# Performance work log

Hardware: AMD Instinct MI355X
Metric: run time of the kernel (lower is better)

## Reference

```python
"""Two-layer hybrid autoregressive decoder trunk (interleaved + parallel mixers, macaron SwiGLU channel mixer).

Layer 0 (even): x += 1/2 SwiGLU(RMSNorm(x));
  x += W_out [ SWA-GQA(q,k,v) | MultiScalePool(p) ],  [q|k|v|p] = RMSNorm(x) @ W_in
  (sliding-window 128 grouped-query attention with per-head sinks, ALiBi, QK-norm;
   causal trailing-window mean pooling over 2/4/8/16 positions minus the token);
  x += 1/2 SwiGLU(RMSNorm(x)).
Layer 1 (odd):  x += 1/2 SwiGLU(RMSNorm(x)); x += RWKV7TimeMix(RMSNorm(x)); x += 1/2 SwiGLU(RMSNorm(x)).

Input  x: (BATCH, SEQ, D_MODEL) float32.
Output  : (BATCH, SEQ, D_MODEL).
"""
import jax, jax.numpy as jnp
from jax import lax

D_MODEL = 1024
BATCH = 8
SEQ = 8192
DEPTH = 2

HEAD_DIM = 64
N_Q_HEADS = 8
N_KV_HEADS = 2
GQA_GROUPS = N_Q_HEADS // N_KV_HEADS
WINDOW = 128
BLOCK = 128
ATTN_WIDTH = N_Q_HEADS * HEAD_DIM
KV_WIDTH = N_KV_HEADS * HEAD_DIM
POOL_WINDOWS = (2, 4, 8, 16)
N_POOL_GROUPS = len(POOL_WINDOWS)
POOL_WIDTH = D_MODEL - ATTN_WIDTH
POOL_GROUP = POOL_WIDTH // N_POOL_GROUPS
AB_IN_WIDTH = ATTN_WIDTH + 2 * KV_WIDTH + POOL_WIDTH
AB_OUT_WIDTH = ATTN_WIDTH + POOL_WIDTH
RWKV_HEAD = 64
RWKV_HEADS = D_MODEL // RWKV_HEAD
DECAY_LORA = 64
AAA_LORA = 64
GATE_LORA = 128
N_SHIFT_MIX = 6
D_FF = 2816
N_A_LAYERS = (DEPTH + 1) // 2
N_C_LAYERS = DEPTH // 2
RMS_EPS = 1e-6
GN_EPS = 64e-5


def rms_norm(x, gain):
    xf = x.astype(jnp.float32)
    y = xf * lax.rsqrt(jnp.mean(xf * xf, axis=-1, keepdims=True) + RMS_EPS)
    return (y * gain.astype(jnp.float32)).astype(x.dtype)


def swiglu(h, w_gate, w_up, w_down):
    return (jax.nn.silu(h @ w_gate) * (h @ w_up)) @ w_down


def alibi_slopes():
    return 2.0 ** (-8.0 * jnp.arange(1, N_Q_HEADS + 1, dtype=jnp.float32) / N_Q_HEADS)


def sliding_window_attention(q, k, v, sinks):
    b, t = q.shape[:2]
    nb = t // BLOCK
    qb = q.reshape(b, nb, BLOCK, N_KV_HEADS, GQA_GROUPS, HEAD_DIM).astype(jnp.float32)

    def band(z):
        zb = z.reshape(b, nb, BLOCK, N_KV_HEADS, HEAD_DIM)
        prev = jnp.concatenate([jnp.zeros_like(zb[:, :1]), zb[:, :-1]], axis=1)
        return jnp.concatenate([prev, zb], axis=2).astype(jnp.float32)

    kb, vb = band(k), band(v)
    qi = jnp.arange(BLOCK)[:, None]
    kj = jnp.arange(2 * BLOCK)[None, :]
    dist = qi - kj + BLOCK
    key_pos = jnp.arange(nb)[:, None, None] * BLOCK + kj[None] - BLOCK
    valid = (dist >= 0) & (dist < WINDOW) & (key_pos >= 0)
    slopes = alibi_slopes().reshape(N_KV_HEADS, GQA_GROUPS)[None, :, :, None, None, None]
    scores = jnp.einsum('bnqhgd,bnkhd->bhgnqk', qb, kb) * (HEAD_DIM ** -0.5)
    scores = jnp.where(valid, scores - slopes * dist.astype(jnp.float32), -jnp.inf)
    sink = sinks.astype(jnp.float32).reshape(1, N_KV_HEADS, GQA_GROUPS, 1, 1, 1)
    m = jnp.maximum(jnp.max(scores, axis=-1, keepdims=True), sink)
    p = jnp.exp(scores - m)
    denom = jnp.sum(p, axis=-1, keepdims=True) + jnp.exp(sink - m)
    out = jnp.einsum('bhgnqk,bnkhd->bnqhgd', p / denom, vb)
    return out.reshape(b, t, ATTN_WIDTH)


def multiscale_pool(p, pool_w, pool_scale):
    b, t, _ = p.shape
    pf = p.astype(jnp.float32)
    count = jnp.arange(1, t + 1, dtype=jnp.float32)[None, :, None]
    outs = []
    for gi, w in enumerate(POOL_WINDOWS):
        pg = pf[..., gi * POOL_GROUP:(gi + 1) * POOL_GROUP]
        cs = jnp.cumsum(pg, axis=1)
        lag = jnp.concatenate([jnp.zeros_like(cs[:, :w]), cs[:, :-w]], axis=1)
        mean = (cs - lag) / jnp.minimum(count, float(w))
        outs.append(jnp.einsum('btc,cd->btd', mean - pg, pool_w[gi].astype(jnp.float32)))
    return (jnp.concatenate(outs, axis=-1) * pool_scale.astype(jnp.float32)).astype(p.dtype)


def mixer_ab(h, w_in, q_norm, k_norm, sinks, pool_w, pool_scale, w_out):
    b, t, _ = h.shape
    z = h @ w_in
    q = z[..., :ATTN_WIDTH].reshape(b, t, N_Q_HEADS, HEAD_DIM)
    k = z[..., ATTN_WIDTH:ATTN_WIDTH + KV_WIDTH].reshape(b, t, N_KV_HEADS, HEAD_DIM)
    v = z[..., ATTN_WIDTH + KV_WIDTH:ATTN_WIDTH + 2 * KV_WIDTH].reshape(b, t, N_KV_HEADS, HEAD_DIM)
    p = z[..., ATTN_WIDTH + 2 * KV_WIDTH:]
    q = rms_norm(q, q_norm)
    k = rms_norm(k, k_norm)
    o_attn = sliding_window_attention(q, k, v, sinks).astype(h.dtype)
    o_pool = multiscale_pool(p, pool_w, pool_scale)
    return jnp.concatenate([o_attn, o_pool], axis=-1) @ w_out


def wkv7_scan(r, w, k, v, a, bvec):
    bsz, t, nh, n = r.shape

    def step(S, inp):
        r_t, w_t, k_t, v_t, a_t, b_t = inp
        sa = jnp.einsum('bhij,bhj->bhi', S, a_t)
        S = S * w_t[:, :, None, :] + sa[..., None] * b_t[:, :, None, :] + v_t[..., None] * k_t[:, :, None, :]
        return S, jnp.einsum('bhij,bhj->bhi', S, r_t)

    S0 = jnp.zeros((bsz, nh, n, n), jnp.float32)
    xs = tuple(jnp.swapaxes(z, 0, 1) for z in (r, w, k, v, a, bvec))
    _, y = lax.scan(step, S0, xs)
    return jnp.swapaxes(y, 0, 1)


def rwkv7_time_mix(h, mu, w_r, w_k, w_v, w0, w1, w2, a0, a1, a2, g1, g2,
                   k_k, k_a, r_k, lnx_w, lnx_b, w_o):
    b, t, d = h.shape
    xx = jnp.concatenate([jnp.zeros_like(h[:, :1]), h[:, :-1]], axis=1) - h
    xr, xw, xk, xv, xa, xg = (h + xx * mu[i] for i in range(N_SHIFT_MIX))
    r = xr @ w_r
    k = xk @ w_k
    v = xv @ w_v
    w = -jax.nn.softplus(-(w0 + jnp.tanh(xw @ w1) @ w2)) - 0.5
    a = jax.nn.sigmoid(a0 + (xa @ a1) @ a2)
    g = jax.nn.sigmoid(xg @ g1) @ g2

    def heads(z):
        return z.reshape(b, t, RWKV_HEADS, RWKV_HEAD).astype(jnp.float32)

    kk = heads(k * k_k)
    kk = kk * lax.rsqrt(jnp.maximum(jnp.sum(kk * kk, axis=-1, keepdims=True), 1e-24))
    k = k * (1 + (a - 1) * k_a)
    r_h, k_h, v_h, a_h = heads(r), heads(k), heads(v), heads(a)
    decay = jnp.exp(-jnp.exp(heads(w)))
    y = wkv7_scan(r_h, decay, k_h, v_h, -kk, kk * a_h)
    mean = jnp.mean(y, axis=-1, keepdims=True)
    var = jnp.mean(jnp.square(y - mean), axis=-1, keepdims=True)
    y = ((y - mean) * lax.rsqrt(var + GN_EPS)).reshape(b, t, d)
    y = y * lnx_w.astype(jnp.float32) + lnx_b.astype(jnp.float32)
    bonus = jnp.sum(r_h * k_h * r_k.astype(jnp.float32), axis=-1, keepdims=True) * v_h
    y = y + bonus.reshape(b, t, d)
    return (y * g.astype(jnp.float32)).astype(h.dtype) @ w_o


def setup_inputs(seed: int = 0) -> dict:
    key = jax.random.key(seed)
    ks = iter(jax.random.split(key, 40))
    f32 = jnp.float32

    def nrm(shape, scale):
        return jax.random.normal(next(ks), shape, f32) * scale

    def gain(shape):
        return 1.0 + nrm(shape, 0.02)

    def unif(shape, lo, hi):
        return jax.random.uniform(next(ks), shape, f32, lo, hi)

    D, F, NA, NC = D_MODEL, D_FF, N_A_LAYERS, N_C_LAYERS
    return {
        "x": nrm((BATCH, SEQ, D), 1.0),
        "ffn_norm": gain((DEPTH, 2, D)),
        "ffn_w_gate": nrm((DEPTH, 2, D, F), D ** -0.5),
        "ffn_w_up": nrm((DEPTH, 2, D, F), D ** -0.5),
        "ffn_w_down": nrm((DEPTH, 2, F, D), F ** -0.5),
        "ab_norm": gain((NA, D)),
        "ab_w_in": nrm((NA, D, AB_IN_WIDTH), D ** -0.5),
        "q_norm": gain((NA, HEAD_DIM)),
        "k_norm": gain((NA, HEAD_DIM)),
        "attn_sinks": nrm((NA, N_Q_HEADS), 1.0),
        "pool_w": nrm((NA, N_POOL_GROUPS, POOL_GROUP, POOL_GROUP), POOL_GROUP ** -0.5),
        "pool_scale": 0.5 + nrm((NA, POOL_WIDTH), 0.05),
        "ab_w_out": nrm((NA, AB_OUT_WIDTH, D), AB_OUT_WIDTH ** -0.5),
        "c_norm": gain((NC, D)),
        "c_mu": unif((NC, N_SHIFT_MIX, D), 0.0, 1.0),
        "c_w_r": nrm((NC, D, D), D ** -0.5),
        "c_w_k": nrm((NC, D, D), D ** -0.5),
        "c_w_v": nrm((NC, D, D), D ** -0.5),
        "c_w0": unif((NC, D), -5.0, 1.0),
        "c_w1": nrm((NC, D, DECAY_LORA), D ** -0.5),
        "c_w2": nrm((NC, DECAY_LORA, D), 0.1 * DECAY_LORA ** -0.5),
        "c_a0": nrm((NC, D), 0.1),
        "c_a1": nrm((NC, D, AAA_LORA), D ** -0.5),
        "c_a2": nrm((NC, AAA_LORA, D), 0.1 * AAA_LORA ** -0.5),
        "c_g1": nrm((NC, D, GATE_LORA), D ** -0.5),
        "c_g2": nrm((NC, GATE_LORA, D), GATE_LORA ** -0.5),
        "c_k_k": 0.85 + nrm((NC, D), 0.02),
        "c_k_a": 1.0 + nrm((NC, D), 0.02),
        "c_r_k": nrm((NC, RWKV_HEADS, RWKV_HEAD), 0.1),
        "c_lnx_w": gain((NC, D)),
        "c_lnx_b": nrm((NC, D), 0.02),
        "c_w_o": nrm((NC, D, D), D ** -0.5),
    }


def reference(x, ffn_norm, ffn_w_gate, ffn_w_up, ffn_w_down,
              ab_norm, ab_w_in, q_norm, k_norm, attn_sinks, pool_w, pool_scale, ab_w_out,
              c_norm, c_mu, c_w_r, c_w_k, c_w_v, c_w0, c_w1, c_w2, c_a0, c_a1, c_a2,
              c_g1, c_g2, c_k_k, c_k_a, c_r_k, c_lnx_w, c_lnx_b, c_w_o):
    for layer in range(DEPTH):
        x = x + 0.5 * swiglu(rms_norm(x, ffn_norm[layer, 0]), ffn_w_gate[layer, 0],
                             ffn_w_up[layer, 0], ffn_w_down[layer, 0])
        j = layer // 2
        if layer % 2 == 0:
            x = x + mixer_ab(rms_norm(x, ab_norm[j]), ab_w_in[j], q_norm[j], k_norm[j],
                             attn_sinks[j], pool_w[j], pool_scale[j], ab_w_out[j])
        else:
            x = x + rwkv7_time_mix(rms_norm(x, c_norm[j]), c_mu[j], c_w_r[j], c_w_k[j], c_w_v[j],
                                   c_w0[j], c_w1[j], c_w2[j], c_a0[j], c_a1[j], c_a2[j],
                                   c_g1[j], c_g2[j], c_k_k[j], c_k_a[j], c_r_k[j],
                                   c_lnx_w[j], c_lnx_b[j], c_w_o[j])
        x = x + 0.5 * swiglu(rms_norm(x, ffn_norm[layer, 1]), ffn_w_gate[layer, 1],
                             ffn_w_up[layer, 1], ffn_w_down[layer, 1])
    return x
```

## Files before the change

kernel.hip:

```cpp
#include <hip/hip_runtime.h>
#include <hip/hip_cooperative_groups.h>
#include <cstdio>
#include <cstdint>
namespace cg = cooperative_groups;

#ifndef MK_N_LAUNCHES
#define MK_N_LAUNCHES 1
#endif

#define LAS __attribute__((address_space(3)))
typedef unsigned short bf16_t;
typedef short bf16x8 __attribute__((ext_vector_type(8)));
typedef short s16x4 __attribute__((ext_vector_type(4)));
typedef float f32x4 __attribute__((ext_vector_type(4)));
typedef float f32x2 __attribute__((ext_vector_type(2)));
typedef float f32x16 __attribute__((ext_vector_type(16)));
typedef unsigned u32x4 __attribute__((ext_vector_type(4)));
typedef unsigned u32x2 __attribute__((ext_vector_type(2)));
typedef __bf16 bf16x2_t __attribute__((ext_vector_type(2)));

constexpr int BATCH = 8, T = 8192, D = 1024, M = BATCH * T, FF = 2816;
constexpr int ZP = 1280;
constexpr int NW = 8, NTHR = 512;
constexpr float RMS_EPS = 1e-6f, GN_EPS = 64e-5f;

constexpr size_t MiB = 1u << 20;
constexpr size_t E_FFN_GU = (size_t)2 * FF * D, E_FFN_D = (size_t)D * FF, E_FFN = E_FFN_GU + E_FFN_D;
constexpr size_t WS_W = 1 * MiB;
constexpr size_t WO_FFN = 0;
constexpr size_t WO_ABIN = 4 * E_FFN, WO_ABOUT = WO_ABIN + (size_t)ZP * D;
constexpr size_t WO_C1 = WO_ABOUT + (size_t)D * D, WO_C1L = WO_C1 + (size_t)3072 * D, WO_C2 = WO_C1 + (size_t)3328 * 2048, WO_CO = WO_C2 + (size_t)3072 * 256, WO_END = WO_CO + (size_t)D * D;
static_assert(WS_W + WO_END * 2 <= 89 * MiB, "weights fit");
constexpr size_t WS_H = 89 * MiB;
constexpr size_t WS_U = 218 * MiB;
constexpr size_t WS_G = WS_U;
constexpr size_t WS_Z = WS_U, WS_O = WS_U + 160 * MiB;
constexpr size_t WS_R = WS_U, WS_K = WS_U + 128 * MiB, WS_V = WS_U + 256 * MiB, WS_E = WS_U + 384 * MiB, WS_A = WS_U + 512 * MiB, WS_Y = WS_U + 640 * MiB;
constexpr size_t WS_L = WS_U + 768 * MiB, WS_RK = WS_L + 32 * MiB, WS_END = WS_RK + 4 * MiB;
static_assert(WS_END <= 1024 * MiB, "workspace map");
constexpr int LDS_BYTES = 147456;

__device__ __forceinline__ unsigned cvt_pk_bf16(float lo, float hi) { f32x2 v = {lo, hi}; bf16x2_t b = __builtin_convertvector(v, bf16x2_t); return __builtin_bit_cast(unsigned, b); }
__device__ __forceinline__ float bf_lo(unsigned u) { return __uint_as_float(u << 16); }
__device__ __forceinline__ float bf_hi(unsigned u) { return __uint_as_float(u & 0xffff0000u); }
__device__ __forceinline__ bf16_t f2bf(float f) { return (bf16_t)(cvt_pk_bf16(f, 0.f) & 0xffffu); }
__device__ __forceinline__ void unpack8(const u32x4 w, float* f) { f[0] = bf_lo(w.x); f[1] = bf_hi(w.x); f[2] = bf_lo(w.y); f[3] = bf_hi(w.y); f[4] = bf_lo(w.z); f[5] = bf_hi(w.z); f[6] = bf_lo(w.w); f[7] = bf_hi(w.w); }
__device__ __forceinline__ u32x4 pack8(const float* f) { u32x4 w; w.x = cvt_pk_bf16(f[0], f[1]); w.y = cvt_pk_bf16(f[2], f[3]); w.z = cvt_pk_bf16(f[4], f[5]); w.w = cvt_pk_bf16(f[6], f[7]); return w; }
__device__ __forceinline__ float fast_exp(float x) { return __builtin_amdgcn_exp2f(x * 1.44269504089f); }
__device__ __forceinline__ float fast_rcp(float x) { return __builtin_amdgcn_rcpf(x); }
__device__ __forceinline__ float sigmoidf_(float x) { return fast_rcp(1.f + fast_exp(-x)); }
__device__ __forceinline__ float wave_sum(float v) {
#pragma unroll
    for (int o = 1; o < 64; o <<= 1) v += __shfl_xor(v, o);
    return v;
}
template <int CTRL> __device__ __forceinline__ float dpp_f(float x) { return __int_as_float(__builtin_amdgcn_update_dpp(0, __float_as_int(x), CTRL, 0xf, 0xf, false)); }
__device__ __forceinline__ float allreduce8(float x) {
    x += dpp_f<0xB1>(x);
    x += dpp_f<0x4E>(x);
    x += dpp_f<0x141>(x);
    return x;
}

__device__ __forceinline__ float allreduce16(float x) {
    x += dpp_f<0xB1>(x); x += dpp_f<0x4E>(x); x += dpp_f<0x141>(x); x += dpp_f<0x140>(x);
    return x;
}

namespace pg8 {
constexpr int BM = 256, BK = 64, HALF = 128, HTB = HALF * BK * 2, STAGE_BYTES = 8 * HTB, NXCD = 8, WGM = 8;
__host__ __device__ __forceinline__ int lds_byte(int r, int c) { const int st = (r >> 4) * 2 + (c >> 5), rr = r & 15, cc = c & 31, ob = rr * 64 + cc * 2; return st * 1024 + (ob ^ (((ob >> 9) & 1) << 5)); }
__host__ __device__ __forceinline__ void stage_rc(int b, int& R, int& C) { const int st = b / 1024, sb = b % 1024, swz = sb ^ (((sb >> 9) & 1) << 5); R = (st >> 1) * 16 + swz / 64; C = (st & 1) * 32 + (swz % 64) / 2; }
__host__ __device__ __forceinline__ int perm32(int rho) { const int n = rho >> 4, i = rho & 15; return 8 * (i >> 2) + 4 * n + (i & 3); }

struct Unit { int pm, pn; };
struct Gemm { const bf16_t* A; const bf16_t* Bt; int M, N, K, lda, padrows; size_t agrp; };

struct StaticOrder {
    int nM, nN, nwg, G, c, rev, pmo;
    __host__ __device__ void init(int M_, int N_, int G_, int c_, int rev_ = 0, int pmo_ = 0) { nM = M_ / BM; nN = N_ / BM; nwg = nM * nN; G = G_; c = c_; rev = rev_; pmo = pmo_; }
    __host__ __device__ bool next(int i, Unit& u) const {
        const long L = (long)i * G + c; if (L >= nwg) return false;
        int wgid = (int)L; { const int q = nwg / NXCD, r = nwg % NXCD, xcd = wgid % NXCD, off = wgid / NXCD; wgid = (xcd < r ? xcd * (q + 1) : r * (q + 1) + (xcd - r) * q) + off; }
        const int nig = WGM * nN, gid = wgid / nig, fm = gid * WGM, gsz = (nM - fm) < WGM ? (nM - fm) : WGM;
        u.pm = fm + ((wgid % nig) % gsz); u.pn = (wgid % nig) / gsz; if (rev) u.pm = nM - 1 - u.pm; u.pm += pmo; return true;
    }
};

template <class Epi, bool ALIGN_EPI>
__device__ __forceinline__ void gemm_phase(LAS unsigned char* lds, const int tid, const Gemm g, const StaticOrder& S, const Epi& E) {
    const int wid = __builtin_amdgcn_readfirstlane(tid >> 6), lane = tid & 63, wr = wid >> 2, wc = wid & 3, fr = lane & 15, fq = lane >> 4;
    int K = g.K, lda = g.lda; asm volatile("" : "+s"(K), "+s"(lda));
    const int nt = K / BK;
    unsigned voffA[2], voffB[2];
#pragma unroll
    for (int i = 0; i < 2; ++i) { int R, C; stage_rc(tid * 16 + i * 8192, R, C); const int Rb = Epi::PERM ? ((R & ~31) + perm32(R & 31)) : R;
        voffA[i] = (unsigned)(R * lda + C) * 2u; voffB[i] = (unsigned)(Rb * K + C) * 2u; }
    const size_t kstep = (size_t)(BK * 2);
    const size_t hstepA = (size_t)HALF * lda * 2, hstepB = (size_t)HALF * K * 2;
    const unsigned ldsw = (unsigned)wid * 1024u;
    const int aoff = lds_byte(wr * 64 + fr, fq * 8), boff = lds_byte(wc * 32 + fr, fq * 8);
#define PG8_AOFF(pm, pn) ((size_t)((size_t)(pm) * 256 + (size_t)((pm) >> 5) * g.padrows) * (size_t)lda * 2 + (size_t)((pn) >> 2) * g.agrp)
#define PG8_SA(b, h) (((b) * 2 + (h)) * HTB)
#define PG8_SB(b, h) ((4 + (b) * 2 + (h)) * HTB)
#define PG8_STAGE(bufoff, gbase, voff) do { _Pragma("unroll") for (int _i = 0; _i < 2; ++_i) \
        __builtin_amdgcn_global_load_lds((const unsigned*)((const char*)(gbase) + (voff)[_i]), (LAS unsigned*)(lds + (bufoff) + ldsw + _i * 8192), 16, 0, 0); } while (0)
#define PG8_LDA(dst, b, h) do { _Pragma("unroll") for (int m = 0; m < 4; ++m) _Pragma("unroll") for (int k = 0; k < 2; ++k) dst[m][k] = *(const LAS bf16x8*)(lds + PG8_SA(b, h) + aoff + m * 2048 + k * 1024); } while (0)
#define PG8_LDB(dst, b, h) do { _Pragma("unroll") for (int n = 0; n < 2; ++n) _Pragma("unroll") for (int k = 0; k < 2; ++k) dst[n][k] = *(const LAS bf16x8*)(lds + PG8_SB(b, h) + boff + n * 2048 + k * 1024); } while (0)
#define PG8_MMA(ai, bj, At, Bt) do { __builtin_amdgcn_s_setprio(1); _Pragma("unroll") for (int m = 0; m < 4; ++m) _Pragma("unroll") for (int n = 0; n < 2; ++n) _Pragma("unroll") for (int k = 0; k < 2; ++k) \
        acc[ai][bj][m][n] = __builtin_amdgcn_mfma_f32_16x16x32_bf16(Bt[n][k], At[m][k], acc[ai][bj][m][n], 0, 0, 0); __builtin_amdgcn_s_setprio(0); } while (0)
#define PG8_WAIT_V(n) asm volatile("s_waitcnt vmcnt(" #n ")" ::: "memory")
#define PG8_WAIT_L(n) asm volatile("s_waitcnt lgkmcnt(" #n ")" ::: "memory")
#define PG8_BAR __builtin_amdgcn_s_barrier()
#define PG8_SCHED __builtin_amdgcn_sched_barrier(0)
    Unit cur, nxt; int ui = 0;
    if (!S.next(0, cur)) return;
    f32x4 acc[2][2][4][2];
#pragma unroll
    for (int a = 0; a < 2; ++a)
#pragma unroll
        for (int b = 0; b < 2; ++b)
#pragma unroll
            for (int m = 0; m < 4; ++m)
#pragma unroll
                for (int n = 0; n < 2; ++n) acc[a][b][m][n] = (f32x4){0.f, 0.f, 0.f, 0.f};
    bf16x8 At[4][2], B0[2][2], B1[2][2];
    const char* cA = (const char*)g.A + PG8_AOFF(cur.pm, cur.pn); const char* cB = (const char*)g.Bt + (size_t)cur.pn * 2 * hstepB;
    PG8_STAGE(PG8_SB(0, 0), cB, voffB); PG8_STAGE(PG8_SB(0, 1), cB + hstepB, voffB); PG8_STAGE(PG8_SA(0, 0), cA, voffA); PG8_STAGE(PG8_SA(0, 1), cA + hstepA, voffA);
    if (wr == 1) PG8_BAR;
    PG8_WAIT_V(2); PG8_BAR;
    PG8_STAGE(PG8_SB(1, 0), cB + kstep, voffB); PG8_STAGE(PG8_SA(1, 0), cA + kstep, voffA); PG8_STAGE(PG8_SB(1, 1), cB + hstepB + kstep, voffB);
    PG8_WAIT_V(6); PG8_BAR;
    for (;;) {
        const bool has_next = S.next(ui + 1, nxt);
        const char* nA = has_next ? (const char*)g.A + PG8_AOFF(nxt.pm, nxt.pn) : cA; const char* nB = has_next ? (const char*)g.Bt + (size_t)nxt.pn * 2 * hstepB : cB;
        for (int t = 0; t < nt; t += 2) {
            const bool last = (t == nt - 2);
            const char* a1 = cA + (size_t)(t + 1) * kstep;
            const char* a2 = last ? nA : cA + (size_t)(t + 2) * kstep; const char* b2 = last ? nB : cB + (size_t)(t + 2) * kstep;
            const char* a3 = a2 + kstep; const char* b3 = b2 + kstep;
            PG8_LDB(B0, 0, 0); PG8_LDB(B1, 0, 1); PG8_SCHED; PG8_LDA(At, 0, 0); PG8_STAGE(PG8_SA(1, 1), a1 + hstepA, voffA);
            PG8_WAIT_V(8); PG8_WAIT_L(0); PG8_BAR; PG8_MMA(0, 0, At, B0); PG8_MMA(0, 1, At, B1); PG8_BAR; PG8_SCHED;
            PG8_LDA(At, 0, 1); PG8_STAGE(PG8_SB(0, 0), b2, voffB); PG8_STAGE(PG8_SB(0, 1), b2 + hstepB, voffB); PG8_STAGE(PG8_SA(0, 0), a2, voffA);
            PG8_WAIT_V(8); PG8_WAIT_L(0); PG8_BAR; PG8_MMA(1, 0, At, B0); PG8_MMA(1, 1, At, B1); PG8_BAR; PG8_SCHED;
            PG8_LDB(B0, 1, 0); PG8_LDB(B1, 1, 1); PG8_SCHED; PG8_LDA(At, 1, 0); PG8_STAGE(PG8_SA(0, 1), a2 + hstepA, voffA);
            PG8_WAIT_V(8); PG8_WAIT_L(0); PG8_BAR; PG8_MMA(0, 0, At, B0); PG8_MMA(0, 1, At, B1); PG8_BAR; PG8_SCHED;
            PG8_LDA(At, 1, 1); PG8_STAGE(PG8_SB(1, 0), b3, voffB); PG8_STAGE(PG8_SB(1, 1), b3 + hstepB, voffB); PG8_STAGE(PG8_SA(1, 0), a3, voffA);
            PG8_WAIT_V(8); PG8_WAIT_L(0); PG8_BAR; PG8_MMA(1, 0, At, B0); PG8_MMA(1, 1, At, B1); PG8_BAR; PG8_SCHED;
        }
        if constexpr (ALIGN_EPI) { if (wr == 0) PG8_BAR; }
        { int t2 = tid; asm volatile("" : "+v"(t2));
          const int w2 = __builtin_amdgcn_readfirstlane(t2 >> 6), l2 = t2 & 63; E(acc, cur, w2 >> 2, w2 & 3, l2 & 15, l2 >> 4); }
        if (!has_next) break;
#pragma unroll
        for (int a = 0; a < 2; ++a)
#pragma unroll
            for (int b = 0; b < 2; ++b)
#pragma unroll
                for (int m = 0; m < 4; ++m)
#pragma unroll
                    for (int n = 0; n < 2; ++n) acc[a][b][m][n] = (f32x4){0.f, 0.f, 0.f, 0.f};
        cur = nxt; cA = nA; cB = nB; ++ui;
        if constexpr (ALIGN_EPI) { if (wr == 1) PG8_BAR; }
    }
    PG8_WAIT_V(0);
    if constexpr (!ALIGN_EPI) { if (wr == 0) PG8_BAR; }
    PG8_BAR;
#undef PG8_AOFF
// ... 284 lines not shown
            {
                float f[32]; float ss = 0.f;
#pragma unroll
                for (int s = 0; s < 4; ++s) unpack8(*(const u32x4*)(Z + tok * ZP + hq * 64 + 16 * s + 8 * h), f + 8 * s);
#pragma unroll
                for (int q = 0; q < 32; ++q) ss += f[q] * f[q];
                ss += __shfl_xor(ss, 32);
                const float rstd = rsqrtf(ss * (1.f / 64.f) + RMS_EPS) * 0.125f;
#pragma unroll
                for (int s = 0; s < 4; ++s) { float t8[8];
#pragma unroll
                    for (int j = 0; j < 8; ++j) t8[j] = f[8 * s + j] * rstd * qn[16 * s + 8 * h + j];
                    qf[s] = __builtin_bit_cast(bf16x8, pack8(t8)); }
            }
            const int kb0 = q0 >> 5;
            f32x16 S[5];
#pragma unroll
            for (int kbi = 0; kbi < 5; ++kbi) {
                f32x16 acc;
#pragma unroll
                for (int i = 0; i < 16; ++i) acc[i] = 0.f;
#pragma unroll
                for (int s = 0; s < 4; ++s) {
                    const bf16x8 kf = *(const LAS bf16x8*)(Ks + (32 * (kb0 + kbi) + r) * KS_STRIDE + 16 * s + 8 * h);
                    acc = __builtin_amdgcn_mfma_f32_32x32x16_bf16(kf, qf[s], acc, 0, 0, 0);
                }
                S[kbi] = acc;
            }
            float mx = -INFINITY;
#pragma unroll
            for (int kbi = 0; kbi < 5; ++kbi)
#pragma unroll
                for (int i = 0; i < 16; ++i) {
                    const int kj = 32 * (kb0 + kbi) + (i & 3) + 8 * (i >> 2) + 4 * h;
                    const int dist = tq + 128 - kj;
                    const bool valid = (dist >= 0) && (dist < 128) && (nb * 128 + kj - 128 >= 0);
                    const float sc = valid ? S[kbi][i] - slope * (float)dist : -INFINITY;
                    S[kbi][i] = sc; mx = fmaxf(mx, sc);
                }
            mx = fmaxf(mx, __shfl_xor(mx, 32));
            mx = fmaxf(mx, sink);
            float den = 0.f;
#pragma unroll
            for (int kbi = 0; kbi < 5; ++kbi)
#pragma unroll
                for (int i = 0; i < 16; ++i) { const float p = fast_exp(S[kbi][i] - mx); S[kbi][i] = p; den += p; }
            den += __shfl_xor(den, 32);
            den += fast_exp(sink - mx);
            const float inv = 1.f / den;
            f32x16 Oa[2];
#pragma unroll
            for (int db = 0; db < 2; ++db)
#pragma unroll
                for (int i = 0; i < 16; ++i) Oa[db][i] = 0.f;
#pragma unroll
            for (int kbi = 0; kbi < 5; ++kbi)
#pragma unroll
                for (int s2 = 0; s2 < 2; ++s2) {
                    u32x4 pw;
                    pw.x = cvt_pk_bf16(S[kbi][8 * s2 + 0], S[kbi][8 * s2 + 1]); pw.y = cvt_pk_bf16(S[kbi][8 * s2 + 2], S[kbi][8 * s2 + 3]);
                    pw.z = cvt_pk_bf16(S[kbi][8 * s2 + 4], S[kbi][8 * s2 + 5]); pw.w = cvt_pk_bf16(S[kbi][8 * s2 + 6], S[kbi][8 * s2 + 7]);
                    const bf16x8 pf = __builtin_bit_cast(bf16x8, pw);
#pragma unroll
                    for (int db = 0; db < 2; ++db) {
                        const LAS bf16_t* vp = Vt + (32 * db + r) * VT_STRIDE + 32 * (kb0 + kbi) + 16 * s2 + 4 * h;
                        const s16x4 lo = *(const LAS s16x4*)vp, hi = *(const LAS s16x4*)(vp + 8);
                        const bf16x8 vf = __builtin_shufflevector(lo, hi, 0, 1, 2, 3, 4, 5, 6, 7);
                        Oa[db] = __builtin_amdgcn_mfma_f32_32x32x16_bf16(vf, pf, Oa[db], 0, 0, 0);
                    }
                }
            bf16_t* orow = O + tok * D + hq * 64;
#pragma unroll
            for (int db = 0; db < 2; ++db)
#pragma unroll
                for (int q = 0; q < 4; ++q) {
                    u32x2 w; w.x = cvt_pk_bf16(Oa[db][4 * q] * inv, Oa[db][4 * q + 1] * inv); w.y = cvt_pk_bf16(Oa[db][4 * q + 2] * inv, Oa[db][4 * q + 3] * inv);
                    *(u32x2*)(orow + 32 * db + 8 * q + 4 * h) = w;
                }
        }
    }
}
__device__ __forceinline__ void pool_phase(unsigned char* ws, int gtid, int NT) {
    const bf16_t* Z = (const bf16_t*)(ws + WS_Z); bf16_t* O = (bf16_t*)(ws + WS_O);
    for (int idx = gtid; idx < M * 64; idx += NT) {
        const int cc = idx & 63, m = idx >> 6, t = m & (T - 1), w = 2 << (cc >> 4);
        const int cnt = (t + 1 < w) ? t + 1 : w;
        float sum[8], cur[8];
        const bf16_t* p = Z + (size_t)m * ZP + 768 + cc * 8;
        unpack8(*(const u32x4*)p, cur);
#pragma unroll
        for (int j = 0; j < 8; ++j) sum[j] = cur[j];
        for (int s = 1; s < cnt; ++s) { float f[8]; unpack8(*(const u32x4*)(p - (size_t)s * ZP), f);
#pragma unroll
            for (int j = 0; j < 8; ++j) sum[j] += f[j]; }
        const float ic = 1.f / (float)cnt;
#pragma unroll
        for (int j = 0; j < 8; ++j) sum[j] = sum[j] * ic - cur[j];
        *(u32x4*)(O + (size_t)m * D + 512 + cc * 8) = pack8(sum);
    }
}

constexpr int SC_TB = 32, SC_STEP = 352;
__device__ __forceinline__ void scan_prep(ArgsP ap, unsigned char* ws, LAS float* buf, int b, int hh, int half, int t0, int p) {
    const int ts = p >> 3, c8 = p & 7;
    const size_t off = ((size_t)b * T + t0 + ts) * D + hh * 64 + c8 * 8;
    float r[8], k[8], v[8], e[8], aa[8];
    unpack8(*(const u32x4*)((const bf16_t*)(ws + WS_R) + off), r);
    unpack8(*(const u32x4*)((const bf16_t*)(ws + WS_K) + off), k);
    unpack8(*(const u32x4*)((const bf16_t*)(ws + WS_V) + off), v);
    unpack8(*(const u32x4*)((const bf16_t*)(ws + WS_E) + off), e);
    unpack8(*(const u32x4*)((const bf16_t*)(ws + WS_A) + off), aa);
    const float* kkp = ap->in[26] + hh * 64 + c8 * 8; const float* kap = ap->in[27] + hh * 64 + c8 * 8; const float* rkp = ap->in[28] + hh * 64 + c8 * 8;
    float kk[8]; float ss = 0.f, rk = 0.f;
#pragma unroll
    for (int j = 0; j < 8; ++j) { kk[j] = k[j] * kkp[j]; ss += kk[j] * kk[j]; k[j] = k[j] * (1.f + (aa[j] - 1.f) * kap[j]); rk += r[j] * k[j] * rkp[j]; }
    ss = allreduce8(ss); rk = allreduce8(rk);
    const float inv = rsqrtf(fmaxf(ss, 1e-24f));
    LAS float* d = buf + ts * SC_STEP + c8 * 40;
#pragma unroll
    for (int j = 0; j < 8; ++j) { const float kn = kk[j] * inv; const int o = (j >> 2) * 20 + (j & 3); d[o] = fast_exp(-e[j]); d[o + 4] = -kn; d[o + 8] = kn * aa[j]; d[o + 12] = k[j]; d[o + 16] = r[j]; }
    if ((c8 >> 2) == half) {
#pragma unroll
        for (int j = 0; j < 8; ++j) buf[ts * SC_STEP + 320 + (c8 & 3) * 8 + j] = v[j]; }
    if (half == 0 && c8 == 0) ((float*)(ws + WS_RK))[((size_t)b * T + t0 + ts) * 16 + hh] = rk;
}
__device__ __forceinline__ void scan_phase(ArgsP ap, unsigned char* ws, LAS unsigned char* lds, const int tid, int G, int bid) {
    const int wave = __builtin_amdgcn_readfirstlane(tid >> 6), lane = tid & 63;
    LAS float* bufs = (LAS float*)lds;
    bf16_t* Y = (bf16_t*)(ws + WS_Y);
    for (int unit = bid; unit < BATCH * 16 * 2; unit += G) {
        const int b = unit >> 5, hh = (unit >> 1) & 15, half = unit & 1;
        __syncthreads();
        if (wave >= 4) scan_prep(ap, ws, bufs, b, hh, half, 0, tid - 256);
        __syncthreads();
        f32x2 S0a = {0.f, 0.f}, S0b = {0.f, 0.f}, S1a = {0.f, 0.f}, S1b = {0.f, 0.f};
        const int cg = lane & 15, il = wave * 8 + 2 * (lane >> 4);
        for (int blk = 0; blk < T / SC_TB; ++blk) {
            LAS float* cur = bufs + (blk & 1) * (SC_TB * SC_STEP);
            if (wave >= 4) { if (blk + 1 < T / SC_TB) scan_prep(ap, ws, bufs + ((blk + 1) & 1) * (SC_TB * SC_STEP), b, hh, half, (blk + 1) * SC_TB, tid - 256); }
            else {
                bf16_t* yp = Y + ((size_t)b * T + blk * SC_TB) * D + hh * 64 + half * 32 + il;
#define V_LO(q) __builtin_shufflevector(q, q, 0, 1)
#define V_HI(q) __builtin_shufflevector(q, q, 2, 3)
#define SC_LOAD(X, ts_) { const LAS f32x4* p_ = (const LAS f32x4*)(cur + (ts_) * SC_STEP + cg * 20); \
                    X##d = p_[0]; X##a = p_[1]; X##b = p_[2]; X##k = p_[3]; X##r = p_[4]; X##v = *(const LAS f32x2*)(cur + (ts_) * SC_STEP + 320 + il); }
#define SC_STEP_DO(X, ts_) { \
                    const f32x2 t0 = S0a * V_LO(X##a) + S0b * V_HI(X##a), t1 = S1a * V_LO(X##a) + S1b * V_HI(X##a); \
                    const float sa0 = allreduce16(t0.x + t0.y), sa1 = allreduce16(t1.x + t1.y); \
                    S0a = S0a * V_LO(X##d) + sa0 * V_LO(X##b) + X##v.x * V_LO(X##k); S0b = S0b * V_HI(X##d) + sa0 * V_HI(X##b) + X##v.x * V_HI(X##k); \
                    S1a = S1a * V_LO(X##d) + sa1 * V_LO(X##b) + X##v.y * V_LO(X##k); S1b = S1b * V_HI(X##d) + sa1 * V_HI(X##b) + X##v.y * V_HI(X##k); \
                    const f32x2 q0 = S0a * V_LO(X##r) + S0b * V_HI(X##r), q1 = S1a * V_LO(X##r) + S1b * V_HI(X##r); \
                    const float y0 = allreduce16(q0.x + q0.y), y1 = allreduce16(q1.x + q1.y); \
                    if (cg == 0) *(unsigned*)(yp + (size_t)(ts_) * D) = cvt_pk_bf16(y0, y1); }
                f32x4 Ad, Aa, Ab, Ak, Ar; f32x2 Av;
                f32x4 Bd, Ba, Bb, Bk, Br; f32x2 Bv;
                SC_LOAD(A, 0)
#pragma unroll
                for (int ts = 0; ts < SC_TB; ts += 2) {
                    SC_LOAD(B, ts + 1)
                    SC_STEP_DO(A, ts)
                    if (ts + 2 < SC_TB) SC_LOAD(A, ts + 2)
                    SC_STEP_DO(B, ts + 1)
                }
#undef SC_LOAD
#undef SC_STEP_DO
#undef V_LO
#undef V_HI
            }
            __syncthreads();
        }
    }
}
__device__ __forceinline__ void prepa_phase(ArgsP ap, unsigned char* ws, int gtid, int NT) {
    const bf16_t* R = (const bf16_t*)(ws + WS_R); const bf16_t* K = (const bf16_t*)(ws + WS_K); const bf16_t* A = (const bf16_t*)(ws + WS_A);
    float* RK = (float*)(ws + WS_RK); float* NRM = (float*)(ws + WS_L);
    for (int idx = gtid; idx < M * 128; idx += NT) {
        const int ch = idx & 127, m = idx >> 7; const size_t off = (size_t)m * D + ch * 8;
        float r[8], k[8], aa[8];
        unpack8(*(const u32x4*)(R + off), r); unpack8(*(const u32x4*)(K + off), k); unpack8(*(const u32x4*)(A + off), aa);
        const float* kkp = ap->in[26] + ch * 8; const float* kap = ap->in[27] + ch * 8; const float* rkp = ap->in[28] + ch * 8;
        float ss = 0.f, rk = 0.f;
// ... 166 lines not shown
        unpack8(*(const u32x4*)(Y + off), y); unpack8(*(const u32x4*)(V + off), v); unpack8(*(const u32x4*)(Gt + off), g);
        float s = 0.f;
#pragma unroll
        for (int j = 0; j < 8; ++j) s += y[j];
        const float mean = allreduce8(s) * (1.f / 64.f);
        float q = 0.f;
#pragma unroll
        for (int j = 0; j < 8; ++j) { y[j] -= mean; q += y[j] * y[j]; }
        const float rstd = rsqrtf(allreduce8(q) * (1.f / 64.f) + GN_EPS);
        const float rk = RK[(size_t)m * 16 + (ch >> 3)];
        float o[8];
#pragma unroll
        for (int j = 0; j < 8; ++j) o[j] = (y[j] * rstd * lw[ch * 8 + j] + lb[ch * 8 + j] + rk * v[j]) * g[j];
#ifdef DBG_SANITIZE
#pragma unroll
        for (int j = 0; j < 8; ++j) if (!(fabsf(o[j]) < 1e30f)) o[j] = 0.f;
#endif
        *(u32x4*)(Zo + off) = pack8(o);
    }
}

#define XB_TMO      128
#define XB_XCNT(j)  (256  + 64 * (j))
#define XB_XSUB(j)  (1280 + 64 * (j))
#define XB_XGEN(j)  (2304 + 64 * (j))
#define XB_TOP      3328
#define XB_TOPGEN   3392
#define XCD_BAR_WORDS 3456
#define XB_SPIN_CAP (1u << 22)
__device__ __forceinline__ unsigned xb_ld(unsigned* p)              { return __hip_atomic_load(p, __ATOMIC_RELAXED, __HIP_MEMORY_SCOPE_AGENT); }
__device__ __forceinline__ unsigned xb_add(unsigned* p, unsigned v) { return __hip_atomic_fetch_add(p, v, __ATOMIC_RELAXED, __HIP_MEMORY_SCOPE_AGENT); }
__device__ __forceinline__ unsigned xb_xcc_id() { return (unsigned)__builtin_amdgcn_s_getreg((3 << 11) | 20) & 0xFu; }
#define XB_SPIN(cond, bar) do { unsigned _sp = 0; while (cond) { __builtin_amdgcn_s_sleep(1); \
    if ((++_sp & 255u) == 0u) { if (xb_ld(&(bar)[XB_TMO])) break; if (_sp > XB_SPIN_CAP) { atomicAdd(&(bar)[XB_TMO], 1u); break; } } } } while (0)
struct XcdBarrier { unsigned* bar; unsigned x; volatile LAS unsigned* st; };
__device__ __forceinline__ XcdBarrier xcd_barrier_post(unsigned* bar, volatile LAS unsigned* st) {
    XcdBarrier b; b.bar = bar; b.x = xb_xcc_id(); b.st = st;
    if (threadIdx.x == 0) (void)xb_add(&bar[XB_XCNT(b.x)], 1u);
    return b;
}
__device__ __forceinline__ void xcd_barrier_complete(unsigned* bar, unsigned x, unsigned& nloc, unsigned& nx) {
    const unsigned G = gridDim.x * gridDim.y * gridDim.z;
    unsigned sum, cnt, mine, sp = 0u;
    for (;;) {
        sum = 0u; cnt = 0u; mine = 0u;
#pragma unroll
        for (unsigned j = 0; j < 16; ++j) { const unsigned c = xb_ld(&bar[XB_XCNT(j)]); sum += c; cnt += (c > 0u) ? 1u : 0u; mine = (j == x) ? c : mine; }
        if (sum == G) break;
        __builtin_amdgcn_s_sleep(1);
        if ((++sp & 255u) == 0u) { if (xb_ld(&bar[XB_TMO])) break; if (sp > XB_SPIN_CAP) { atomicAdd(&bar[XB_TMO], 1u); break; } }
    }
    nloc = mine > 0u ? mine : 1u; nx = cnt > 0u ? cnt : 1u;
}
__device__ __forceinline__ void xcd_barrier(const XcdBarrier& b) {
    asm volatile("s_waitcnt vmcnt(0)" ::: "memory");
    __syncthreads();
    if (threadIdx.x == 0) {
        unsigned* bar = b.bar;
        __builtin_amdgcn_s_waitcnt(0);
        unsigned nloc = b.st[0], nx = b.st[1];
        if (nloc == 0u) { xcd_barrier_complete(bar, b.x, nloc, nx); b.st[0] = nloc; b.st[1] = nx; }
        const unsigned old = xb_add(&bar[XB_XSUB(b.x)], 1u);
        const unsigned gen = old / nloc;
        if (old + 1u == (gen + 1u) * nloc) {
            __builtin_amdgcn_fence(__ATOMIC_RELEASE, "agent");
            asm volatile("s_waitcnt vmcnt(0)" ::: "memory");
            const unsigned og = xb_add(&bar[XB_TOP], 1u);
            const unsigned tg = og / nx;
            if (og + 1u == (tg + 1u) * nx) xb_add(&bar[XB_TOPGEN], 1u);
            else XB_SPIN(xb_ld(&bar[XB_TOPGEN]) == tg, bar);
            __builtin_amdgcn_fence(__ATOMIC_ACQUIRE, "agent");
            xb_add(&bar[XB_XGEN(b.x)], 1u);
            asm volatile("s_waitcnt vmcnt(0)" ::: "memory");
        } else {
            XB_SPIN(xb_ld(&bar[XB_XGEN(b.x)]) == gen, bar);
            __builtin_amdgcn_fence(__ATOMIC_ACQUIRE, "agent");
            asm volatile("s_waitcnt vmcnt(0)" ::: "memory");
        }
    }
    __syncthreads();
}

enum PhaseKind { PK_PRO = 0, PK_NORM, PK_UP, PK_DOWN, PK_ABIN, PK_ATTN, PK_ABOUT, PK_G1, PK_G2, PK_SCAN, PK_POST, PK_COUT, PK_PREPA, PK_G1L };
#ifndef FFN_SPLIT
#define FFN_SPLIT 2
#endif
constexpr int NS = FFN_SPLIT, N_PHASES = 16 + 8 * NS;
__device__ __forceinline__ int ffn_code(int f, int p) { return ((p & 1) ? PK_DOWN : PK_UP) | ((f + 4 * (p >> 1)) << 4); }
__device__ __forceinline__ int phase_code(int ph) {
    int p = ph;
    if (p == 0) return PK_PRO;
    p -= 1; if (p < 2 * NS) return ffn_code(0, p);
    p -= 2 * NS; if (p < 4) return p == 0 ? (PK_NORM | (4 << 4)) : (p == 1 ? PK_ABIN : (p == 2 ? PK_ATTN : PK_ABOUT));
    p -= 4; if (p == 0) return PK_NORM | (1 << 4);
    p -= 1; if (p < 2 * NS) return ffn_code(1, p);
    p -= 2 * NS; if (p == 0) return PK_NORM | (2 << 4);
    p -= 1; if (p < 2 * NS) return ffn_code(2, p);
    p -= 2 * NS;
    if (p < 8) { switch (p) { case 0: return PK_NORM | (5 << 4); case 1: return PK_G1; case 2: return PK_G1L; case 3: return PK_G2; case 4: return PK_PREPA; case 5: return PK_SCAN; case 6: return PK_POST; default: return PK_COUT; } }
    p -= 8; if (p == 0) return PK_NORM | (3 << 4);
    p -= 1; return ffn_code(3, p);
}
__global__ void __launch_bounds__(NTHR) fwd_megakernel(Args args) {
    extern __shared__ __attribute__((aligned(16))) unsigned char lds_raw[];
    ArgsP ap0 = (ArgsP)__builtin_amdgcn_kernarg_segment_ptr();
    const int lo = ap0->ph_lo, hi = ap0->ph_hi;
    volatile LAS unsigned* xst = (volatile LAS unsigned*)((LAS unsigned char*)lds_raw + 131072 + 64);
    if (threadIdx.x < 2) xst[threadIdx.x] = 0u;
    __syncthreads();
    const XcdBarrier xbar = xcd_barrier_post((unsigned*)(ap0->ws + 65536), xst);
#pragma unroll 1
    for (int ph = lo; ph < hi; ++ph) {
        ArgsP ap = ap0; asm volatile("" : "+s"(ap));
        int tid = threadIdx.x; asm volatile("" : "+v"(tid));
        unsigned char* ws = ap->ws;
        LAS unsigned char* lds = (LAS unsigned char*)lds_raw;
        const int lane = tid & 63, wave = __builtin_amdgcn_readfirstlane(tid >> 6);
        int G = gridDim.x, bid = blockIdx.x; asm volatile("" : "+s"(G), "+s"(bid));
        const int gw = bid * NW + wave, NGW = G * NW, gtid = bid * NTHR + tid, NT = G * NTHR;
        bf16_t* Wb = (bf16_t*)(ws + WS_W);
        bf16_t* H = (bf16_t*)(ws + WS_H);
        float* X = ap->out;
        const int code = phase_code(ph), kind = code & 15, sel = code >> 4;
#ifdef SKIP_MASK
        if ((SKIP_MASK >> ph) & 1) { } else
#endif
        if (kind == PK_PRO) {
            prologue_phase(ap, ws, lds, gw, NGW, wave, lane);
            norm_phase(ap->in[0], ap->in[1], H, 0, gw, NGW, lane, 0);
        } else if (kind == PK_NORM) {
            const float* gain = sel < 4 ? ap->in[1] + (size_t)sel * D : (sel == 4 ? ap->in[5] : ap->in[13]);
            norm_phase(X, gain, H, sel == 5 ? 1 : 0, gw, NGW, lane, ph & 1, ap->in[14], (bf16_t*)(ws + WS_E));
        } else if (kind == PK_UP) {
            const int f = sel & 3, part = sel >> 2;
            const bf16_t* Wgu = Wb + WO_FFN + (size_t)f * E_FFN;
            pg8::Gemm g{H, Wgu, M, 2 * FF, D, D, 0, 0}; pg8::StaticOrder S; S.init(M / NS, 2 * FF, G, bid, ph & 1, part * (M / NS / 256));
            pg8::EpiSwiglu E{(bf16_t*)(ws + WS_G), FF};
            pg8::gemm_phase<pg8::EpiSwiglu, true>(lds, tid, g, S, E);
        } else if (kind == PK_DOWN || kind == PK_ABOUT || kind == PK_COUT) {
            const bool isdown = (kind == PK_DOWN), isab = (kind == PK_ABOUT);
            const size_t a_off = isdown ? WS_G : (isab ? WS_O : WS_R);
            const int f = sel & 3, part = sel >> 2;
            const size_t b_off = isdown ? (WO_FFN + (size_t)f * E_FFN + E_FFN_GU) : (isab ? WO_ABOUT : WO_CO);
            const int Kd = isdown ? FF : D;
            const float* xin = ap->in[0];
            const float* base = (isdown && f == 0) ? xin : (const float*)X;
            const float scale = isdown ? 0.5f : 1.0f;
            pg8::Gemm g{(const bf16_t*)(ws + a_off), Wb + b_off, M, D, Kd, Kd, 0, 0};
            pg8::EpiResid E{base, X, D, scale};
            pg8::StaticOrder S; S.init(isdown ? M / NS : M, D, G, bid, ph & 1, isdown ? part * (M / NS / 256) : 0);
            pg8::gemm_phase<pg8::EpiResid, true>(lds, tid, g, S, E);
        } else if (kind == PK_ABIN) {
            pg8::Gemm g{H, Wb + WO_ABIN, M, ZP, D, D, 0, 0}; pg8::StaticOrder S; S.init(M, ZP, G, bid, ph & 1);
            pg8::EpiBf16<0> E{(bf16_t*)(ws + WS_Z), ZP, nullptr, nullptr, nullptr, 0};
            pg8::gemm_phase<pg8::EpiBf16<0>, true>(lds, tid, g, S, E);
        } else if (kind == PK_ATTN) {
            attn_phase(ap, ws, lds, tid, G, bid);
            pool_phase(ws, gtid, NT);
        } else if (kind == PK_G1) {
            pg8::Gemm g{(const bf16_t*)(ws + WS_E), Wb + WO_C1, M, 3072, D, D, 0, (size_t)128 * MiB}; pg8::StaticOrder S; S.init(M, 3072, G, bid, ph & 1);
            pg8::EpiBf16<1> E{(bf16_t*)(ws + WS_R), D, (bf16_t*)(ws + WS_L), nullptr, nullptr, (size_t)64 * MiB};
            pg8::gemm_phase<pg8::EpiBf16<1>, true>(lds, tid, g, S, E);
        } else if (kind == PK_G1L) {
            pg8::Gemm g{H, Wb + WO_C1L, M, 256, 2048, D, 1, 0}; pg8::StaticOrder S; S.init(M, 256, G, bid, ph & 1);
            pg8::EpiBf16<3> E{(bf16_t*)(ws + WS_R), D, (bf16_t*)(ws + WS_L), nullptr, nullptr, (size_t)64 * MiB};
            pg8::gemm_phase<pg8::EpiBf16<3>, true>(lds, tid, g, S, E);
        } else if (kind == PK_G2) {
            pg8::Gemm g{(const bf16_t*)(ws + WS_L), Wb + WO_C2, M, 3072, 256, 256, 0, 0}; pg8::StaticOrder S; S.init(M, 3072, G, bid, ph & 1);
            pg8::EpiBf16<2> E{(bf16_t*)(ws + WS_E), D, H, ap->in[18], ap->in[21], (size_t)64 * MiB};
            pg8::gemm_phase<pg8::EpiBf16<2>, true>(lds, tid, g, S, E);
        } else if (kind == PK_PREPA) {
            prepa_phase(ap, ws, gtid, NT);
        } else if (kind == PK_SCAN) {
            scan_chunked_phase(ap, ws, lds, tid, G, bid);
        } else {
            post_phase(ap, ws, gtid, NT);
        }
        if (ph + 1 < hi) { if (ph == lo) cg::this_grid().sync(); else xcd_barrier(xbar); }
    }
}

extern "C" void kernel_launch(void* const* d_in, const int* in_sizes, int n_in, void* d_out, int out_size, void* d_ws, size_t ws_size, hipStream_t stream) {
    static int grid = 0;
    if (grid == 0) {
        if (n_in != 32 || in_sizes[0] != M * D || out_size != M * D || ws_size < WS_END) {
            fprintf(stderr, "kernel_launch: unexpected problem: n_in %d in0 %d out %d ws %zu (need %zu)\n", n_in, n_in > 0 ? in_sizes[0] : -1, out_size, ws_size, (size_t)WS_END); grid = -1; return; }
        int dev = 0, cus = 0, per_cu = 0;
        (void)hipGetDevice(&dev); (void)hipDeviceGetAttribute(&cus, hipDeviceAttributeMultiprocessorCount, dev);
        if (hipFuncSetAttribute((const void*)fwd_megakernel, hipFuncAttributeMaxDynamicSharedMemorySize, LDS_BYTES) != hipSuccess) { fprintf(stderr, "kernel_launch: hipFuncSetAttribute failed\n"); grid = -1; return; }
        if (hipOccupancyMaxActiveBlocksPerMultiprocessor(&per_cu, (const void*)fwd_megakernel, NTHR, LDS_BYTES) != hipSuccess || per_cu < 1) { fprintf(stderr, "kernel_launch: occupancy query says %d blocks per CU\n", per_cu); per_cu = 1; }
        (void)hipGetLastError();
        grid = cus * 1;
    }
    if (grid < 0) return;
    if (hipMemsetAsync((char*)d_ws + 65536, 0, XCD_BAR_WORDS * 4, stream) != hipSuccess) { fprintf(stderr, "kernel_launch: memset failed\n"); return; }
    Args a{};
    for (int i = 0; i < 32; ++i) a.in[i] = (const float*)d_in[i];
    a.out = (float*)d_out; a.ws = (unsigned char*)d_ws;
#if MK_N_LAUNCHES == 1
    a.ph_lo = 0; a.ph_hi = N_PHASES;
    void* kargs[] = {&a};
    hipError_t e = hipLaunchCooperativeKernel((const void*)fwd_megakernel, dim3(grid), dim3(NTHR), kargs, LDS_BYTES, stream);
    if (e != hipSuccess) fprintf(stderr, "kernel_launch: cooperative launch failed: %s (grid %d)\n", hipGetErrorString(e), grid);
#else
    for (int p = 0; p < N_PHASES; ++p) { a.ph_lo = p; a.ph_hi = p + 1; hipLaunchKernelGGL(fwd_megakernel, dim3(grid), dim3(NTHR), LDS_BYTES, stream, a); }
#endif
}
```

Before: 7.479 ms.

## Use sliding running-sum pooling and drop FFN row-split phases

```diff
diff --git a/kernel.hip b/kernel.hip
--- a/kernel.hip
+++ b/kernel.hip
@@ -77,13 +77,13 @@
 struct Gemm { const bf16_t* A; const bf16_t* Bt; int M, N, K, lda, padrows; size_t agrp; };
 
 struct StaticOrder {
-    int nM, nN, nwg, G, c, rev, pmo;
-    __host__ __device__ void init(int M_, int N_, int G_, int c_, int rev_ = 0, int pmo_ = 0) { nM = M_ / BM; nN = N_ / BM; nwg = nM * nN; G = G_; c = c_; rev = rev_; pmo = pmo_; }
+    int nM, nN, nwg, G, c, rev;
+    __host__ __device__ void init(int M_, int N_, int G_, int c_, int rev_ = 0) { nM = M_ / BM; nN = N_ / BM; nwg = nM * nN; G = G_; c = c_; rev = rev_; }
     __host__ __device__ bool next(int i, Unit& u) const {
         const long L = (long)i * G + c; if (L >= nwg) return false;
         int wgid = (int)L; { const int q = nwg / NXCD, r = nwg % NXCD, xcd = wgid % NXCD, off = wgid / NXCD; wgid = (xcd < r ? xcd * (q + 1) : r * (q + 1) + (xcd - r) * q) + off; }
         const int nig = WGM * nN, gid = wgid / nig, fm = gid * WGM, gsz = (nM - fm) < WGM ? (nM - fm) : WGM;
-        u.pm = fm + ((wgid % nig) % gsz); u.pn = (wgid % nig) / gsz; if (rev) u.pm = nM - 1 - u.pm; u.pm += pmo; return true;
+        u.pm = fm + ((wgid % nig) % gsz); u.pn = (wgid % nig) / gsz; if (rev) u.pm = nM - 1 - u.pm; return true;
     }
 };
 
@@ -534,21 +534,33 @@
 }
 __device__ __forceinline__ void pool_phase(unsigned char* ws, int gtid, int NT) {
     const bf16_t* Z = (const bf16_t*)(ws + WS_Z); bf16_t* O = (bf16_t*)(ws + WS_O);
-    for (int idx = gtid; idx < M * 64; idx += NT) {
-        const int cc = idx & 63, m = idx >> 6, t = m & (T - 1), w = 2 << (cc >> 4);
-        const int cnt = (t + 1 < w) ? t + 1 : w;
-        float sum[8], cur[8];
-        const bf16_t* p = Z + (size_t)m * ZP + 768 + cc * 8;
-        unpack8(*(const u32x4*)p, cur);
-#pragma unroll
-        for (int j = 0; j < 8; ++j) sum[j] = cur[j];
-        for (int s = 1; s < cnt; ++s) { float f[8]; unpack8(*(const u32x4*)(p - (size_t)s * ZP), f);
-#pragma unroll
-            for (int j = 0; j < 8; ++j) sum[j] += f[j]; }
-        const float ic = 1.f / (float)cnt;
-#pragma unroll
-        for (int j = 0; j < 8; ++j) sum[j] = sum[j] * ic - cur[j];
-        *(u32x4*)(O + (size_t)m * D + 512 + cc * 8) = pack8(sum);
+    constexpr int RUN = 32;
+    for (int idx = gtid; idx < (M / RUN) * 64; idx += NT) {
+        const int cc = idx & 63, m0 = (idx >> 6) * RUN, t0 = m0 & (T - 1), w = 2 << (cc >> 4);
+        const bf16_t* p = Z + (size_t)m0 * ZP + 768 + cc * 8;
+        float sum[8];
+#pragma unroll
+        for (int j = 0; j < 8; ++j) sum[j] = 0.f;
+#pragma unroll
+        for (int sb = 1; sb <= 16; ++sb) { if (sb <= w && t0 - sb >= 0) { float f[8]; unpack8(*(const u32x4*)(p - (ptrdiff_t)sb * ZP), f);
+#pragma unroll
+            for (int j = 0; j < 8; ++j) sum[j] += f[j]; } }
+#pragma unroll 8
+        for (int i = 0; i < RUN; ++i) {
+            const int t = t0 + i;
+            float cur[8], old[8];
+            unpack8(*(const u32x4*)(p + (size_t)i * ZP), cur);
+            const bool has_old = (t - w >= 0);
+            unpack8(*(const u32x4*)(p + (ptrdiff_t)(has_old ? i - w : i) * ZP), old);
+#pragma unroll
+            for (int j = 0; j < 8; ++j) sum[j] += cur[j] - (has_old ? old[j] : 0.f);
+            const int cnt = (t + 1 < w) ? t + 1 : w;
+            const float ic = 1.f / (float)cnt;
+            float o[8];
+#pragma unroll
+            for (int j = 0; j < 8; ++j) o[j] = sum[j] * ic - cur[j];
+            *(u32x4*)(O + (size_t)(m0 + i) * D + 512 + cc * 8) = pack8(o);
+        }
     }
 }
 
@@ -881,24 +893,17 @@
 }
 
 enum PhaseKind { PK_PRO = 0, PK_NORM, PK_UP, PK_DOWN, PK_ABIN, PK_ATTN, PK_ABOUT, PK_G1, PK_G2, PK_SCAN, PK_POST, PK_COUT, PK_PREPA, PK_G1L };
-#ifndef FFN_SPLIT
-#define FFN_SPLIT 2
-#endif
-constexpr int NS = FFN_SPLIT, N_PHASES = 16 + 8 * NS;
-__device__ __forceinline__ int ffn_code(int f, int p) { return ((p & 1) ? PK_DOWN : PK_UP) | ((f + 4 * (p >> 1)) << 4); }
+constexpr int N_PHASES = 24;
 __device__ __forceinline__ int phase_code(int ph) {
-    int p = ph;
-    if (p == 0) return PK_PRO;
-    p -= 1; if (p < 2 * NS) return ffn_code(0, p);
-    p -= 2 * NS; if (p < 4) return p == 0 ? (PK_NORM | (4 << 4)) : (p == 1 ? PK_ABIN : (p == 2 ? PK_ATTN : PK_ABOUT));
-    p -= 4; if (p == 0) return PK_NORM | (1 << 4);
-    p -= 1; if (p < 2 * NS) return ffn_code(1, p);
-    p -= 2 * NS; if (p == 0) return PK_NORM | (2 << 4);
-    p -= 1; if (p < 2 * NS) return ffn_code(2, p);
-    p -= 2 * NS;
-    if (p < 8) { switch (p) { case 0: return PK_NORM | (5 << 4); case 1: return PK_G1; case 2: return PK_G1L; case 3: return PK_G2; case 4: return PK_PREPA; case 5: return PK_SCAN; case 6: return PK_POST; default: return PK_COUT; } }
-    p -= 8; if (p == 0) return PK_NORM | (3 << 4);
-    p -= 1; return ffn_code(3, p);
+    switch (ph) {
+        case 0: return PK_PRO;
+        case 1: return PK_UP | (0 << 4);   case 2: return PK_DOWN | (0 << 4);
+        case 3: return PK_NORM | (4 << 4); case 4: return PK_ABIN; case 5: return PK_ATTN; case 6: return PK_ABOUT;
+        case 7: return PK_NORM | (1 << 4); case 8: return PK_UP | (1 << 4);  case 9: return PK_DOWN | (1 << 4);
+        case 10: return PK_NORM | (2 << 4); case 11: return PK_UP | (2 << 4); case 12: return PK_DOWN | (2 << 4);
+        case 13: return PK_NORM | (5 << 4); case 14: return PK_G1; case 15: return PK_G1L; case 16: return PK_G2; case 17: return PK_PREPA; case 18: return PK_SCAN; case 19: return PK_POST; case 20: return PK_COUT;
+        case 21: return PK_NORM | (3 << 4); case 22: return PK_UP | (3 << 4); default: return PK_DOWN | (3 << 4);
+    }
 }
 __global__ void __launch_bounds__(NTHR) fwd_megakernel(Args args) {
     extern __shared__ __attribute__((aligned(16))) unsigned char lds_raw[];
@@ -931,23 +936,21 @@
             const float* gain = sel < 4 ? ap->in[1] + (size_t)sel * D : (sel == 4 ? ap->in[5] : ap->in[13]);
             norm_phase(X, gain, H, sel == 5 ? 1 : 0, gw, NGW, lane, ph & 1, ap->in[14], (bf16_t*)(ws + WS_E));
         } else if (kind == PK_UP) {
-            const int f = sel & 3, part = sel >> 2;
-            const bf16_t* Wgu = Wb + WO_FFN + (size_t)f * E_FFN;
-            pg8::Gemm g{H, Wgu, M, 2 * FF, D, D, 0, 0}; pg8::StaticOrder S; S.init(M / NS, 2 * FF, G, bid, ph & 1, part * (M / NS / 256));
+            const bf16_t* Wgu = Wb + WO_FFN + (size_t)sel * E_FFN;
+            pg8::Gemm g{H, Wgu, M, 2 * FF, D, D, 0, 0}; pg8::StaticOrder S; S.init(M, 2 * FF, G, bid, ph & 1);
             pg8::EpiSwiglu E{(bf16_t*)(ws + WS_G), FF};
             pg8::gemm_phase<pg8::EpiSwiglu, true>(lds, tid, g, S, E);
         } else if (kind == PK_DOWN || kind == PK_ABOUT || kind == PK_COUT) {
             const bool isdown = (kind == PK_DOWN), isab = (kind == PK_ABOUT);
             const size_t a_off = isdown ? WS_G : (isab ? WS_O : WS_R);
-            const int f = sel & 3, part = sel >> 2;
-            const size_t b_off = isdown ? (WO_FFN + (size_t)f * E_FFN + E_FFN_GU) : (isab ? WO_ABOUT : WO_CO);
+            const size_t b_off = isdown ? (WO_FFN + (size_t)sel * E_FFN + E_FFN_GU) : (isab ? WO_ABOUT : WO_CO);
             const int Kd = isdown ? FF : D;
             const float* xin = ap->in[0];
-            const float* base = (isdown && f == 0) ? xin : (const float*)X;
+            const float* base = (isdown && sel == 0) ? xin : (const float*)X;
             const float scale = isdown ? 0.5f : 1.0f;
             pg8::Gemm g{(const bf16_t*)(ws + a_off), Wb + b_off, M, D, Kd, Kd, 0, 0};
             pg8::EpiResid E{base, X, D, scale};
-            pg8::StaticOrder S; S.init(isdown ? M / NS : M, D, G, bid, ph & 1, isdown ? part * (M / NS / 256) : 0);
+            pg8::StaticOrder S; S.init(M, D, G, bid, ph & 1);
             pg8::gemm_phase<pg8::EpiResid, true>(lds, tid, g, S, E);
         } else if (kind == PK_ABIN) {
             pg8::Gemm g{H, Wb + WO_ABIN, M, ZP, D, D, 0, 0}; pg8::StaticOrder S; S.init(M, ZP, G, bid, ph & 1);
```

New measurement: 7.372 ms (median of 2 runs). About the same (-1.4%).
